# Kernel tuning notes

Measured on AMD Instinct MI355X. Metric: run time of the kernel, lower is better.

## Reference

```python
"""Hybrid decoder block: Hymba-style meta tokens, Conformer macaron SwiGLU FFNs, and a
Griffin-style gated parallel merge of two token mixers (Conformer convolution module and
S5 diagonal complex state-space layer).

Inputs:  x (BATCH, SEQ, D_MODEL) float32 plus learned parameters (per-layer tensors carry
         a leading DEPTH axis; meta tokens and final norm are shared).
Output:  (BATCH, SEQ, D_MODEL); the 16 meta-token positions are dropped.
All mixing is causal: the depthwise convolution is left-padded and the SSM is a forward scan.
"""
import math
import jax, jax.numpy as jnp
from jax import lax

D_MODEL = 1024
BATCH = 4
SEQ = 4096
DEPTH = 1

N_META = 16
D_FF = 2816
D_CONV = 512
CONV_WIDTH = 31
D_SSM = 512
SSM_GROUP = 16
N_SSM_GROUPS = D_SSM // SSM_GROUP
SSM_STATE = 64
N_BRANCHES = 2
D_IN = 2 * D_CONV + D_SSM + N_BRANCHES * D_MODEL
DT_MIN = 1e-3
DT_MAX = 1e-1
EPS = 1e-6


def rms_norm(x, g):
    xf = x.astype(jnp.float32)
    y = xf * lax.rsqrt(jnp.mean(xf * xf, axis=-1, keepdims=True) + EPS)
    return (y * g.astype(jnp.float32)).astype(x.dtype)


def swiglu_ffn(x, w1, w3, w2):
    return (jax.nn.silu(x @ w1) * (x @ w3)) @ w2


def conformer_conv_branch(a, dw, dw_b, ln_g, ln_b, w_proj):
    """a: (B, L, 2*D_CONV) pointwise-projected input -> (B, L, D_MODEL)."""
    v, g = jnp.split(a, 2, axis=-1)
    z = v * jax.nn.sigmoid(g)
    z = lax.conv_general_dilated(
        z, dw[:, None, :].astype(z.dtype), window_strides=(1,),
        padding=((CONV_WIDTH - 1, 0),),
        dimension_numbers=("NWC", "WIO", "NWC"),
        feature_group_count=D_CONV) + dw_b
    zf = z.astype(jnp.float32)
    mu = jnp.mean(zf, axis=-1, keepdims=True)
    var = jnp.mean(jnp.square(zf - mu), axis=-1, keepdims=True)
    zf = (zf - mu) * lax.rsqrt(var + EPS) * ln_g.astype(jnp.float32) + ln_b.astype(jnp.float32)
    z = jax.nn.silu(zf).astype(a.dtype)
    return z @ w_proj


def s5_branch(u, lam_re, lam_im, log_dt, b_re, b_im, c_re, c_im, d_skip, w_v, w_g):
    """u: (B, L, D_SSM) -> (B, L, D_MODEL). Grouped MIMO complex-diagonal SSM, ZOH, then GLU."""
    bsz, seq_len, _ = u.shape
    uf = u.astype(jnp.float32).reshape(bsz, seq_len, N_SSM_GROUPS, SSM_GROUP)
    lam = lax.complex(lam_re.astype(jnp.float32), lam_im.astype(jnp.float32))
    dt = jnp.exp(log_dt.astype(jnp.float32))[:, None]
    lam_bar = jnp.exp(lam * dt)
    b = lax.complex(b_re.astype(jnp.float32), b_im.astype(jnp.float32))
    b_bar = ((lam_bar - 1.0) / lam)[..., None] * b
    bu = jnp.einsum("blgh,gph->blgp", uf.astype(jnp.complex64), b_bar)
    a = jnp.broadcast_to(lam_bar, bu.shape)

    def combine(e1, e2):
        a1, s1 = e1
        a2, s2 = e2
        return a1 * a2, a2 * s1 + s2

    _, states = lax.associative_scan(combine, (a, bu), axis=1)
    c = lax.complex(c_re.astype(jnp.float32), c_im.astype(jnp.float32))
    y = jnp.einsum("blgp,ghp->blgh", states, c).real \
        + d_skip.astype(jnp.float32).reshape(N_SSM_GROUPS, SSM_GROUP) * uf
    y = jax.nn.gelu(y.reshape(bsz, seq_len, D_SSM)).astype(u.dtype)
    return (y @ w_v) * jax.nn.sigmoid(y @ w_g)


def setup_inputs(seed: int = 0) -> dict:
    key = jax.random.key(seed)
    ks = jax.random.split(key, 32)
    f32 = jnp.float32
    nrm = lambda k, shape, scale: jax.random.normal(k, shape, f32) * scale
    gain = lambda k, shape: 1.0 + 0.02 * jax.random.normal(k, shape, f32)
    G, P, H = N_SSM_GROUPS, SSM_STATE, SSM_GROUP
    n_idx = jnp.arange(P, dtype=f32)
    return {
        "x": nrm(ks[0], (BATCH, SEQ, D_MODEL), 1.0),
        "meta_tokens": nrm(ks[1], (N_META, D_MODEL), 1.0),
        "ffn1_norm": gain(ks[2], (DEPTH, D_MODEL)),
        "ffn1_w1": nrm(ks[3], (DEPTH, D_MODEL, D_FF), D_MODEL ** -0.5),
        "ffn1_w3": nrm(ks[4], (DEPTH, D_MODEL, D_FF), D_MODEL ** -0.5),
        "ffn1_w2": nrm(ks[5], (DEPTH, D_FF, D_MODEL), D_FF ** -0.5),
        "mix_norm": gain(ks[6], (DEPTH, D_MODEL)),
        "w_in": nrm(ks[7], (DEPTH, D_MODEL, D_IN), D_MODEL ** -0.5),
        "b_gate": nrm(ks[8], (DEPTH, N_BRANCHES * D_MODEL), 0.01),
        "conv_dw": nrm(ks[9], (DEPTH, CONV_WIDTH, D_CONV), CONV_WIDTH ** -0.5),
        "conv_dw_b": nrm(ks[10], (DEPTH, D_CONV), 0.01),
        "conv_ln_g": gain(ks[11], (DEPTH, D_CONV)),
        "conv_ln_b": nrm(ks[12], (DEPTH, D_CONV), 0.01),
        "conv_proj": nrm(ks[13], (DEPTH, D_CONV, D_MODEL), D_CONV ** -0.5),
        "ssm_lam_re": -0.5 + 0.01 * jax.random.normal(ks[14], (DEPTH, G, P), f32),
        "ssm_lam_im": math.pi * n_idx + 0.01 * jax.random.normal(ks[15], (DEPTH, G, P), f32),
        "ssm_log_dt": jax.random.uniform(ks[16], (DEPTH, G), f32,
                                         minval=math.log(DT_MIN), maxval=math.log(DT_MAX)),
        "ssm_b_re": nrm(ks[17], (DEPTH, G, P, H), (2.0 * H) ** -0.5),
        "ssm_b_im": nrm(ks[18], (DEPTH, G, P, H), (2.0 * H) ** -0.5),
        "ssm_c_re": nrm(ks[19], (DEPTH, G, H, P), (2.0 * P) ** -0.5),
        "ssm_c_im": nrm(ks[20], (DEPTH, G, H, P), (2.0 * P) ** -0.5),
        "ssm_d": nrm(ks[21], (DEPTH, D_SSM), 1.0),
        "ssm_w_v": nrm(ks[22], (DEPTH, D_SSM, D_MODEL), D_SSM ** -0.5),
        "ssm_w_g": nrm(ks[23], (DEPTH, D_SSM, D_MODEL), D_SSM ** -0.5),
        "w_out": nrm(ks[24], (DEPTH, D_MODEL, D_MODEL), D_MODEL ** -0.5),
        "ffn2_norm": gain(ks[25], (DEPTH, D_MODEL)),
        "ffn2_w1": nrm(ks[26], (DEPTH, D_MODEL, D_FF), D_MODEL ** -0.5),
        "ffn2_w3": nrm(ks[27], (DEPTH, D_MODEL, D_FF), D_MODEL ** -0.5),
        "ffn2_w2": nrm(ks[28], (DEPTH, D_FF, D_MODEL), D_FF ** -0.5),
        "final_norm": gain(ks[29], (D_MODEL,)),
    }


def reference(x, meta_tokens, ffn1_norm, ffn1_w1, ffn1_w3, ffn1_w2, mix_norm, w_in, b_gate,
              conv_dw, conv_dw_b, conv_ln_g, conv_ln_b, conv_proj,
              ssm_lam_re, ssm_lam_im, ssm_log_dt, ssm_b_re, ssm_b_im, ssm_c_re, ssm_c_im,
              ssm_d, ssm_w_v, ssm_w_g, w_out, ffn2_norm, ffn2_w1, ffn2_w3, ffn2_w2, final_norm):
    bsz = x.shape[0]
    meta = jnp.broadcast_to(meta_tokens[None].astype(x.dtype), (bsz, N_META, D_MODEL))
    h = jnp.concatenate([meta, x], axis=1)
    for l in range(DEPTH):
        h = h + 0.5 * swiglu_ffn(rms_norm(h, ffn1_norm[l]), ffn1_w1[l], ffn1_w3[l], ffn1_w2[l])
        u = rms_norm(h, mix_norm[l])
        proj = u @ w_in[l]
        conv_in, ssm_in, gate_in = jnp.split(proj, [2 * D_CONV, 2 * D_CONV + D_SSM], axis=-1)
        y_conv = conformer_conv_branch(conv_in, conv_dw[l], conv_dw_b[l], conv_ln_g[l],
                                       conv_ln_b[l], conv_proj[l])
        y_ssm = s5_branch(ssm_in, ssm_lam_re[l], ssm_lam_im[l], ssm_log_dt[l], ssm_b_re[l],
                          ssm_b_im[l], ssm_c_re[l], ssm_c_im[l], ssm_d[l], ssm_w_v[l], ssm_w_g[l])
        g_conv, g_ssm = jnp.split(jax.nn.sigmoid(gate_in + b_gate[l]), 2, axis=-1)
        h = h + (g_conv * y_conv + g_ssm * y_ssm) @ w_out[l]
        h = h + 0.5 * swiglu_ffn(rms_norm(h, ffn2_norm[l]), ffn2_w1[l], ffn2_w3[l], ffn2_w2[l])
    h = rms_norm(h, final_norm)
    return h[:, N_META:]
```

## Files before the change

### kernel.hip

```cpp
#include <hip/hip_runtime.h>
#include <cstdio>
#include <cstdint>

#ifndef MK_N_LAUNCHES
#define MK_N_LAUNCHES 1
#endif
#ifndef DUPK
#define DUPK -1
#endif

__device__ __forceinline__ int lane_id_opaque() { int l; asm volatile("v_mbcnt_lo_u32_b32 %0, -1, 0\n\tv_mbcnt_hi_u32_b32 %0, -1, %0" : "=v"(l)); return l; }
namespace pg8 {
#define PG8_LAS __attribute__((address_space(3)))
typedef unsigned short bf16_t;
typedef short bf16x8 __attribute__((ext_vector_type(8)));
typedef float f32x4 __attribute__((ext_vector_type(4)));
typedef unsigned u32x4 __attribute__((ext_vector_type(4)));
constexpr int BM = 256, BK = 64, HALF = 128, HTB = HALF * BK * 2, STAGE_BYTES = 8 * HTB, NXCD = 8, WGM = 8;

__host__ __device__ __forceinline__ int lds_byte(int r, int c) { const int st = (r >> 4) * 2 + (c >> 5), rr = r & 15, cc = c & 31, ob = rr * 64 + cc * 2; return st * 1024 + (ob ^ (((ob >> 9) & 1) << 5)); }
__host__ __device__ __forceinline__ void stage_rc(int b, int& R, int& C) { const int st = b / 1024, sb = b % 1024, swz = sb ^ (((sb >> 9) & 1) << 5); R = (st >> 1) * 16 + swz / 64; C = (st & 1) * 32 + (swz % 64) / 2; }
__host__ __device__ __forceinline__ int perm32(int rho) { const int n = rho >> 4, i = rho & 15; return 8 * (i >> 2) + 4 * n + (i & 3); }

struct Unit { int pm, pn, kind; const char* A; const char* B; };
// ... 372 lines not shown
                    float uu[8]; unpack8(*(const v4u*)(UX + ((size_t)(g * (NCH + 1) + b * 256 + r) * UXK + tt * 16 + h0)), uu);
                    f32x4 o0, o1;
#pragma unroll
                    for (int j = 0; j < 4; ++j) { o0[j] = fgelu_tanh(acc[ai][bj][m][0][j] + d0[j] * uu[j]); o1[j] = fgelu_tanh(acc[ai][bj][m][1][j] + d1[j] * uu[4 + j]); }
                    *(v4u*)(Y + ((size_t)(b * SEQ + r * 16 + tt) * DSSM + g * 16 + h0)) = pack8(o0, o1); }
                asm volatile("" ::: "memory"); }
    }
};
struct EpiMerge {
    const bf16* G; bf16* MC; bf16* MG;
    __device__ __forceinline__ void operator()(const f32x4 (&acc)[2][2][4][2], const Unit& u, int wr, int wc) const {
        const int lane_ = lane_id_opaque(), fr = lane_ & 15, fq = lane_ >> 4;
        const int row0 = u.pm * 256 + wr * 64 + fr;
        if (u.kind == 0) {
#pragma unroll
            for (int ai = 0; ai < 2; ++ai)
#pragma unroll
                for (int m = 0; m < 4; ++m) { const int row = row0 + ai * 128 + m * 16;
#pragma unroll
                    for (int bj = 0; bj < 2; ++bj) { const int c = u.pn * 256 + bj * 128 + wc * 32 + 8 * fq;
                        float gg[8]; unpack8(*(const v4u*)(G + (size_t)row * 2048 + c), gg); f32x4 o0, o1;
#pragma unroll
                        for (int j = 0; j < 4; ++j) { o0[j] = gg[j] * acc[ai][bj][m][0][j]; o1[j] = gg[4 + j] * acc[ai][bj][m][1][j]; }
                        *(v4u*)(MC + (size_t)row * D + c) = pack8(o0, o1); } }
        } else {
            const int c = u.pn * 256 + (u.kind - 1) * 128 + wc * 32 + 8 * fq;
#pragma unroll
            for (int ai = 0; ai < 2; ++ai)
#pragma unroll
                for (int m = 0; m < 4; ++m) { const int row = row0 + ai * 128 + m * 16;
                    float gg[8], mc[8]; unpack8(*(const v4u*)(G + (size_t)row * 2048 + D + c), gg); unpack8(*(const v4u*)(MC + (size_t)row * D + c), mc); f32x4 o0, o1;
#pragma unroll
                    for (int j = 0; j < 4; ++j) { o0[j] = mc[j] + gg[j] * (acc[ai][0][m][0][j] * fsigmoid(acc[ai][1][m][0][j])); o1[j] = mc[4 + j] + gg[4 + j] * (acc[ai][0][m][1][j] * fsigmoid(acc[ai][1][m][1][j])); }
                    *(v4u*)(MG + (size_t)row * D + c) = pack8(o0, o1); }
        }
    }
};
struct SsmOrder {
    int G, c; const char* UX; const char* BS2;
    __device__ __forceinline__ bool next(int i, Unit& u) const { const int L = i * G + c; if (L >= BATCH * NG) return false; const int b = L / NG, g = L % NG; u.pm = b; u.pn = g; u.kind = 0;
        u.A = UX + ((size_t)(g * (NCH + 1) + b * 256) * UXK) * 2; u.B = BS2 + (size_t)g * 256 * UXK * 2; return true; }
    __device__ __forceinline__ void a_ready(const Unit&) const {}
    __device__ __forceinline__ void done(const Unit&) const {}
};
struct MergeOrder {
    int G, c; const char* ZC; const char* Y; const char* WCAT;
    __device__ __forceinline__ bool next(int i, Unit& u) const { int pm, pn; const int su = i / 3, k = i - 3 * su; if (!pg8::static_tile(su, G, c, M / 256, D / 256, pm, pn)) return false; u.pm = pm; u.pn = pn; u.kind = k;
        u.A = (k == 0 ? ZC : Y) + (size_t)pm * 256 * 512 * 2; u.B = WCAT + (size_t)(k == 0 ? pn * 256 : 1024 + (2 * pn + k - 1) * 256) * 512 * 2; return true; }
    __device__ __forceinline__ void a_ready(const Unit&) const {}
    __device__ __forceinline__ void done(const Unit& u) const { if (u.kind == 0) asm volatile("s_waitcnt vmcnt(0)" ::: "memory"); }
};

__device__ __forceinline__ void p0_transpose_item(const float* W, int K, int N, bf16* WT, const float* gain, LAS float* scr, int k0, int n0, int drow0, int lane) {
    float v[32];
    const float* src = W + (size_t)(k0 + (lane >> 5)) * N + n0 + (lane & 31);
#pragma unroll
    for (int i = 0; i < 32; ++i) v[i] = src[(size_t)(2 * i) * N];
#pragma unroll
    for (int i = 0; i < 32; ++i) scr[(2 * i + (lane >> 5)) * 33 + (lane & 31)] = v[i];
    LDS_WAIT(); asm volatile("" ::: "memory");
    const int c = lane & 7;
    f32x4 g0 = (f32x4){1.f, 1.f, 1.f, 1.f}, g1 = g0; if (gain) { g0 = *(const f32x4*)(gain + k0 + 8 * c); g1 = *(const f32x4*)(gain + k0 + 8 * c + 4); }
#pragma unroll
    for (int j = 0; j < 4; ++j) { const int n = (lane >> 3) + 8 * j; const LAS float* s = scr + (8 * c) * 33 + n;
        v4u o; o.x = pk2(s[0 * 33] * g0[0], s[1 * 33] * g0[1]); o.y = pk2(s[2 * 33] * g0[2], s[3 * 33] * g0[3]); o.z = pk2(s[4 * 33] * g1[0], s[5 * 33] * g1[1]); o.w = pk2(s[6 * 33] * g1[2], s[7 * 33] * g1[3]);
        *(GAS v4u*)(WT + (size_t)(drow0 + n) * K + k0 + 8 * c) = o; }
    LDS_WAIT(); asm volatile("" ::: "memory");
}
__device__ __forceinline__ int glu_row(int n) { return 256 * (n >> 7) + (n & 127); }

constexpr int I_UP = (D / 64) * (DFF / 32), I_DN = (DFF / 64) * (D / 32), I_INP = (D / 64) * (DIN / 32), I_CP = (DCONV / 64) * (D / 32), I_WO = (D / 64) * (D / 32);
constexpr int T_W13A = 2 * I_UP, T_W2A = T_W13A + I_DN, T_WIN = T_W2A + I_INP, T_WCAT = T_WIN + 3 * I_CP, T_WOUT = T_WCAT + I_WO, T_W13B = T_WOUT + 2 * I_UP, T_W2B = T_W13B + I_DN;
__device__ __forceinline__ void weight_item(const Args& args, unsigned char* ws, LAS float* scr, int it, int lane) {
    if (it < T_W13A || (it >= T_WOUT && it < T_W13B)) { const bool second = it >= T_WOUT; int r = it - (second ? T_WOUT : 0); const int which = r / I_UP; r -= which * I_UP; const int nblk = DFF / 32, k0 = 64 * (r / nblk), n0 = 32 * (r % nblk);
        const float* W = second ? (which ? args.in[I_F2W3] : args.in[I_F2W1]) : (which ? args.in[I_F1W3] : args.in[I_F1W1]);
        p0_transpose_item(W, D, DFF, (bf16*)(ws + (second ? WS_W13B : WS_W13A)), second ? args.in[I_F2N] : args.in[I_F1N], scr, k0, n0, glu_row(n0) + which * 128, lane); return; }
    if (it < T_W2A || it >= T_W13B) { const bool second = it >= T_W13B; const int r = it - (second ? T_W13B : T_W13A); const int nblk = D / 32, k0 = 64 * (r / nblk), n0 = 32 * (r % nblk);
        p0_transpose_item(second ? args.in[I_F2W2] : args.in[I_F1W2], DFF, D, (bf16*)(ws + (second ? WS_W2B : WS_W2A)), nullptr, scr, k0, n0, n0, lane); return; }
    if (it < T_WIN) { const int r = it - T_W2A; const int nblk = DIN / 32, k0 = 64 * (r / nblk), n0 = 32 * (r % nblk);
        const int dr = n0 < 512 ? glu_row(n0) : n0 < 1024 ? glu_row(n0 - 512) + 128 : n0;
        p0_transpose_item(args.in[I_WIN], D, DIN, (bf16*)(ws + WS_WIN), args.in[I_MIXN], scr, k0, n0, dr, lane); return; }
    if (it < T_WCAT) { int r = it - T_WIN; const int which = r / I_CP; r -= which * I_CP; const int nblk = D / 32, k0 = 64 * (r / nblk), n0 = 32 * (r % nblk);
        const int dr = which == 0 ? n0 : 1024 + glu_row(n0) + (which == 2 ? 128 : 0);
        p0_transpose_item(which == 0 ? args.in[I_CPROJ] : which == 1 ? args.in[I_WV] : args.in[I_WG], DCONV, D, (bf16*)(ws + WS_WCAT), nullptr, scr, k0, n0, dr, lane); return; }
    { const int r = it - T_WCAT; const int nblk = D / 32, k0 = 64 * (r / nblk), n0 = 32 * (r % nblk); p0_transpose_item(args.in[I_WOUT], D, D, (bf16*)(ws + WS_WOUT), nullptr, scr, k0, n0, n0, lane); }
}

__device__ __forceinline__ void ssm_prep_job(Frame& F, const Args& args, int g) {
    LAS f32x2* lamP = (LAS f32x2*)(F.lds + RING_OFF);
    LAS f32x2* Bb = lamP + 17 * 64;
    LAS f32x2* Cc = Bb + 64 * 16;
    LAS float* Kk = (LAS float*)(Cc + 16 * 64);
    const float* lam_re = args.in[I_LRE]; const float* lam_im = args.in[I_LIM]; const float* log_dt = args.in[I_LDT];
    const float* b_re = args.in[I_BRE]; const float* b_im = args.in[I_BIM]; const float* c_re = args.in[I_CRE]; const float* c_im = args.in[I_CIM];
    const int tid = F.tid;
    const float dt = expf(log_dt[g]);
    if (tid < 64) { const int p = tid; const float a = lam_re[g * PS + p] * dt, bb = lam_im[g * PS + p] * dt, ea = expf(a), sb = sinf(bb), cb = cosf(bb);
        const float lx = ea * cb, ly = ea * sb; float px = 1.f, py = 0.f;
        for (int k = 0; k <= 16; ++k) { lamP[k * 64 + p] = (f32x2){px, py}; const float nx = px * lx - py * ly, ny = px * ly + py * lx; px = nx; py = ny; } }
    for (int i = tid; i < 1024; i += 512) { const int p = i >> 4;
        const float lr = lam_re[g * PS + p], li = lam_im[g * PS + p], a = lr * dt, bb = li * dt, ea = expf(a), sb = sinf(bb), cb = cosf(bb), sh = sinf(0.5f * bb);
        const float nr = expm1f(a) * cb - 2.f * sh * sh, ni = ea * sb, den = 1.f / (lr * lr + li * li), fr_ = (nr * lr + ni * li) * den, fi_ = (ni * lr - nr * li) * den;
        const float br = b_re[(size_t)g * 1024 + i], bi = b_im[(size_t)g * 1024 + i];
        Bb[i] = (f32x2){fr_ * br - fi_ * bi, fr_ * bi + fi_ * br};
        Cc[i] = (f32x2){c_re[(size_t)g * 1024 + i], c_im[(size_t)g * 1024 + i]}; }
    __syncthreads();
    for (int o = tid; o < 4096; o += 512) { const int k = o >> 8, h = (o >> 4) & 15, hp = o & 15; float s = 0.f;
        for (int p = 0; p < 64; ++p) { const f32x2 c = Cc[h * 64 + p], l = lamP[k * 64 + p], b = Bb[p * 16 + hp]; const float tr = l.x * b.x - l.y * b.y, ti = l.x * b.y + l.y * b.x; s += c.x * tr - c.y * ti; }
        Kk[o] = s; }
    __syncthreads();
    GAS unsigned* bs2 = (GAS unsigned*)(F.ws + WS_BS2) + (size_t)g * 256 * (UXK / 2);
    for (int i = tid; i < 256 * (UXK / 2); i += 512) { const int n = i / (UXK / 2), kp = (i % (UXK / 2)) * 2, t = n >> 4, h = n & 15; float v0, v1;
        if (kp < 256) { const int s = kp >> 4, hp = kp & 15; const bool on = s <= t; const int kb = (((t - s) & 15) << 8) + (h << 4) + hp; v0 = on ? Kk[kb] : 0.f; v1 = on ? Kk[kb + 1] : 0.f; }
        else { const int p = (kp - 256) >> 1; const f32x2 c = Cc[h * 64 + p], l = lamP[(t + 1) * 64 + p]; v0 = c.x * l.x - c.y * l.y; v1 = -(c.x * l.y + c.y * l.x); }
        bs2[i] = pk2(v0, v1); }
    GAS unsigned* wsi = (GAS unsigned*)(F.ws + WS_WSI) + (size_t)g * 128 * 128;
    for (int i = tid; i < 128 * 128; i += 512) { const int n = i >> 7, kp = (i & 127) * 2, p = n >> 1, c = n & 1, s = kp >> 4, h = kp & 15;
        const f32x2 l = lamP[(15 - s) * 64 + p], b0 = Bb[p * 16 + h], b1 = Bb[p * 16 + h + 1];
        const float v0 = c ? (l.x * b0.y + l.y * b0.x) : (l.x * b0.x - l.y * b0.y), v1 = c ? (l.x * b1.y + l.y * b1.x) : (l.x * b1.x - l.y * b1.y);
        wsi[i] = pk2(v0, v1); }
    if (tid < 64) ((GAS f32x2*)(F.ws + WS_LAMC))[g * 64 + tid] = lamP[16 * 64 + tid];
    __syncthreads();
}

template <int NS, bool NORM, class Fn>
__device__ __forceinline__ void meta_job(Frame& F, const float* A, int K, const bf16* Bt0, const bf16* Bt1, const Fn& fn) {
    LAS float* red = (LAS float*)(F.lds + RING_OFF);
    LAS float* rsc = red + 8 * 16 * 32;
    const int lane = F.lane, w = F.wave, fr = lane & 15, fq = lane >> 4;
    if (NORM) {
#pragma unroll
        for (int rr = 0; rr < 2; ++rr) { const int row = 2 * w + rr; float s = 0.f; for (int c = lane; c < D; c += 64) { const float v = A[(size_t)row * K + c]; s += v * v; } s = wave_sum(s); if (lane == 0) rsc[row] = 1.0f / sqrtf(s * (1.0f / D) + EPS); }
    } else if (F.tid < 16) rsc[F.tid] = 1.f;
    f32x4 acc[NS];
#pragma unroll
    for (int s = 0; s < NS; ++s) acc[s] = (f32x4){0.f, 0.f, 0.f, 0.f};
    const int kw = K / 8, kbase = w * kw;
#pragma unroll 4
    for (int k = kbase; k < kbase + kw; k += 32) {
        const f32x4 a0 = *(const f32x4*)(A + (size_t)fr * K + k + 8 * fq), a1 = *(const f32x4*)(A + (size_t)fr * K + k + 8 * fq + 4);
        const v4u ap = pack8(a0, a1); const bf16x8 af = __builtin_bit_cast(bf16x8, ap);
#pragma unroll
        for (int s = 0; s < NS; ++s) { const bf16x8 bf = *(const bf16x8*)((s == 0 ? Bt0 : Bt1) + (size_t)fr * K + k + 8 * fq); acc[s] = __builtin_amdgcn_mfma_f32_16x16x32_bf16(bf, af, acc[s], 0, 0, 0); } }
#pragma unroll
    for (int s = 0; s < NS; ++s) *(LAS f32x4*)(red + (w * 16 + fr) * 32 + s * 16 + 4 * fq) = acc[s];
    __syncthreads();
    if (F.tid < 256) { const int rr = F.tid >> 4, j = F.tid & 15; float v0 = 0.f, v1 = 0.f;
#pragma unroll
        for (int ww = 0; ww < 8; ++ww) { v0 += red[(ww * 16 + rr) * 32 + j]; if (NS > 1) v1 += red[(ww * 16 + rr) * 32 + 16 + j]; }
        const float sc = rsc[rr]; fn(rr, j, v0 * sc, v1 * sc); }
    __syncthreads();
}

__device__ __forceinline__ void ssm_statein_job(Frame& F, int g, int cb) {
    const int lane = F.lane, w = F.wave, fr = lane & 15, fq = lane >> 4;
    const bf16* UX = (const bf16*)(F.ws + WS_UX); const bf16* Wb = (const bf16*)(F.ws + WS_WSI) + (size_t)g * 128 * 256;
    float* S = (float*)(F.ws + WS_S);
    const int ci0 = 256 * cb + 32 * w;
    const bf16* Ab = UX + (size_t)(g * (NCH + 1) + ci0) * UXK;
    f32x4 acc[2][8];
#pragma unroll
    for (int mt = 0; mt < 2; ++mt)
#pragma unroll
        for (int nt = 0; nt < 8; ++nt) acc[mt][nt] = (f32x4){0.f, 0.f, 0.f, 0.f};
#pragma unroll 2
    for (int ks = 0; ks < 8; ++ks) { bf16x8 a[2], b[8];
#pragma unroll
        for (int mt = 0; mt < 2; ++mt) a[mt] = *(const bf16x8*)(Ab + (size_t)(16 * mt + fr) * UXK + 32 * ks + 8 * fq);
#pragma unroll
        for (int nt = 0; nt < 8; ++nt) b[nt] = *(const bf16x8*)(Wb + (size_t)(16 * nt + fr) * 256 + 32 * ks + 8 * fq);
#pragma unroll
        for (int mt = 0; mt < 2; ++mt)
#pragma unroll
            for (int nt = 0; nt < 8; ++nt) acc[mt][nt] = __builtin_amdgcn_mfma_f32_16x16x32_bf16(b[nt], a[mt], acc[mt][nt], 0, 0, 0); }
#pragma unroll
    for (int mt = 0; mt < 2; ++mt)
#pragma unroll
        for (int nt = 0; nt < 8; ++nt) *(f32x4*)(S + ((size_t)(ci0 + 16 * mt + fr) * NG + g) * 128 + 16 * nt + 4 * fq) = acc[mt][nt];
    if (cb == 0 && w == 0) {
        const bf16* Am = UX + (size_t)(g * (NCH + 1) + NCH) * UXK; f32x4 am[8];
#pragma unroll
        for (int nt = 0; nt < 8; ++nt) am[nt] = (f32x4){0.f, 0.f, 0.f, 0.f};
#pragma unroll 2
        for (int ks = 0; ks < 8; ++ks) { const bf16x8 a = *(const bf16x8*)(Am + 32 * ks + 8 * fq);
#pragma unroll
            for (int nt = 0; nt < 8; ++nt) { const bf16x8 b = *(const bf16x8*)(Wb + (size_t)(16 * nt + fr) * 256 + 32 * ks + 8 * fq); am[nt] = __builtin_amdgcn_mfma_f32_16x16x32_bf16(b, a, am[nt], 0, 0, 0); } }
        if (fr == 0) {
#pragma unroll
            for (int nt = 0; nt < 8; ++nt) *(f32x4*)((float*)(F.ws + WS_SMETA) + g * 128 + 16 * nt + 4 * fq) = am[nt]; }
    }
}

__device__ __forceinline__ void conv_job(Frame& F, const Args& args, int jt) {
    LAS unsigned char* zs = F.lds + RING_OFF;
    LAS float* cs = (LAS float*)(F.lds + RING_OFF + 62 * 1024);
    const bf16* Z = (const bf16*)(F.ws + WS_Z); bf16* ZC = (bf16*)(F.ws + WS_ZC);
    const int tid = F.tid, row0 = 32 * jt, b = row0 / SEQ, t0 = row0 % SEQ;
    for (int i = tid; i < 62 * 64; i += 512) { const int ri = i >> 6, cb = (i & 63) * 16, ti = t0 - 30 + ri; v4u v = (v4u){0u, 0u, 0u, 0u};
        if (ti >= 0) v = *(const v4u*)((const char*)Z + (size_t)(b * SEQ + ti) * 1024 + cb);
        else if (ti >= -NMETA) v = *(const v4u*)((const char*)Z + (size_t)(M + NMETA + ti) * 1024 + cb);
        *(LAS v4u*)(zs + ri * 1024 + cb) = v; }
    const int cp = tid & 255, th = tid >> 8;
    const float* dw = args.in[I_DW]; f32x2 wgt[CWID];
#pragma unroll
    for (int k = 0; k < CWID; ++k) wgt[k] = *(const f32x2*)(dw + k * DCONV + 2 * cp);
    const f32x2 bias = *(const f32x2*)(args.in[I_DWB] + 2 * cp);
    __syncthreads();
#pragma unroll 1
    for (int hf = 0; hf < 2; ++hf) {
        f32x2 acc[8];
#pragma unroll
        for (int t = 0; t < 8; ++t) acc[t] = bias;
        const LAS unsigned char* zb = zs + (16 * th + 8 * hf) * 1024 + 4 * cp;
#pragma unroll
        for (int i = 0; i < 38; ++i) { const unsigned zz = *(const LAS unsigned*)(zb + i * 1024); const float z0 = bf2f(zz & 0xffffu), z1 = bf2f(zz >> 16);
#pragma unroll
            for (int t = 0; t < 8; ++t) { const int k = i - t; if (k >= 0 && k < CWID) { acc[t].x += wgt[k].x * z0; acc[t].y += wgt[k].y * z1; } } }
#pragma unroll
        for (int t = 0; t < 8; ++t) *(LAS f32x2*)(cs + (16 * th + 8 * hf + t) * 512 + 2 * cp) = acc[t];
    }
    __syncthreads();
    const int lane = F.lane, w = F.wave;
    const f32x4 g0 = *(const f32x4*)(args.in[I_LNG] + 4 * lane), g1 = *(const f32x4*)(args.in[I_LNG] + 256 + 4 * lane), b0 = *(const f32x4*)(args.in[I_LNB] + 4 * lane), b1 = *(const f32x4*)(args.in[I_LNB] + 256 + 4 * lane);
#pragma unroll
    for (int q = 0; q < 4; ++q) { const int t = 4 * w + q; const f32x4 x0 = *(const LAS f32x4*)(cs + t * 512 + 4 * lane), x1 = *(const LAS f32x4*)(cs + t * 512 + 256 + 4 * lane);
        const float mu = wave_sum((x0[0] + x0[1]) + (x0[2] + x0[3]) + (x1[0] + x1[1]) + (x1[2] + x1[3])) * (1.f / DCONV);
        const f32x4 d0 = x0 - mu, d1 = x1 - mu;
        const float var = wave_sum((d0[0] * d0[0] + d0[1] * d0[1]) + (d0[2] * d0[2] + d0[3] * d0[3]) + (d1[0] * d1[0] + d1[1] * d1[1]) + (d1[2] * d1[2] + d1[3] * d1[3])) * (1.f / DCONV);
        const float rstd = 1.0f / sqrtf(var + EPS); f32x4 o0 = d0 * rstd * g0 + b0, o1 = d1 * rstd * g1 + b1;
#pragma unroll
        for (int j = 0; j < 4; ++j) { o0[j] = fsilu(o0[j]); o1[j] = fsilu(o1[j]); }
        bf16* zr = ZC + (size_t)(row0 + t) * DCONV;
        *(v2u*)(zr + 4 * lane) = (v2u){cvt_pk_bf16(o0[0], o0[1]), cvt_pk_bf16(o0[2], o0[3])}; *(v2u*)(zr + 256 + 4 * lane) = (v2u){cvt_pk_bf16(o1[0], o1[1]), cvt_pk_bf16(o1[2], o1[3])}; }
    __syncthreads();
}

__device__ __forceinline__ void ssm_scan_job(Frame& F, int b, int g) {
    LAS f32x2* Sl = (LAS f32x2*)(F.lds + RING_OFF);
    const float* S = (const float*)(F.ws + WS_S); bf16* UX = (bf16*)(F.ws + WS_UX);
    const int lane = F.lane, w = F.wave;
#pragma unroll 8
    for (int i = 0; i < 32; ++i) { const int ci = 32 * w + i; Sl[ci * 64 + lane] = *(const f32x2*)(S + ((size_t)(b * 256 + ci) * NG + g) * 128 + 2 * lane); }
    __syncthreads();
    if (w == 0) { const f32x2 lc = ((const f32x2*)(F.ws + WS_LAMC))[g * 64 + lane]; f32x2 x = *(const f32x2*)((const float*)(F.ws + WS_SMETA) + g * 128 + 2 * lane);
        unsigned* xp = (unsigned*)(UX + (size_t)(g * (NCH + 1) + b * 256) * UXK + 256) + lane;
#pragma unroll 8
        for (int ci = 0; ci < 256; ++ci) { xp[(size_t)ci * (UXK / 2)] = pk2(x.x, x.y); const f32x2 s = Sl[ci * 64 + lane]; const float nx = lc.x * x.x - lc.y * x.y + s.x, ny = lc.x * x.y + lc.y * x.x + s.y; x.x = nx; x.y = ny; }
        VM_WAIT(); }
    __syncthreads();
}

__global__ void __launch_bounds__(NWAVES * 64, 2) hyb_fwd(Args args) {
    extern __shared__ __attribute__((aligned(16))) unsigned char lds[];
    Frame F;
    F.lds = (LAS unsigned char*)lds; F.MISC = (volatile LAS unsigned*)(F.lds + MISC_OFF);
    F.wave = __builtin_amdgcn_readfirstlane((int)threadIdx.x >> 6); F.lane = lane_id_opaque(); F.tid = F.wave * 64 + F.lane;
    F.G = gridDim.x; { const int bx = blockIdx.x; F.vcu = (F.G % 8 == 0) ? (bx % 8) * (F.G / 8) + bx / 8 : bx; }
    F.ws = args.ws; F.out = args.out; F.ctl = (gu32*)(args.ws + WS_CTL);
    for (int u = F.tid; u < (LDS_BYTES - LDSCTL_OFF) / 4; u += NWAVES * 64) ((LAS unsigned*)(F.lds + LDSCTL_OFF))[u] = 0u;
    __syncthreads();
    const int bli = (N_LAUNCHES == PER_PHASE) ? 0 : args.li;
    XcdBarrier bar; bar.bar = (unsigned*)(F.ctl + CW_BAR) + bli * XCD_BAR_WORDS; bar.x = 0; bar.st = nullptr;
    if (N_LAUNCHES != PER_PHASE) bar = xcd_barrier_post((unsigned*)(F.ctl + CW_BAR) + bli * XCD_BAR_WORDS, F.MISC + 8);
    const int lo = args.ph_lo, hi = args.ph_hi;
#ifndef PHMASK
#define PHMASK 0x7ff
#endif
#define IN(k) (((PHMASK >> (k)) & 1) && lo <= (k) && (k) < hi)
#define SEAM(k) do { if (IN(k) && IN((k) + 1)) xcd_barrier(bar); F.lane = lane_id_opaque(); F.tid = F.wave * 64 + F.lane; } while (0)
    unsigned char* ws = F.ws;
    bf16* W13A = (bf16*)(ws + WS_W13A); bf16* W2A = (bf16*)(ws + WS_W2A); bf16* WIN = (bf16*)(ws + WS_WIN); bf16* WCAT = (bf16*)(ws + WS_WCAT); bf16* WOUT = (bf16*)(ws + WS_WOUT);
    bf16* W13B = (bf16*)(ws + WS_W13B); bf16* W2B = (bf16*)(ws + WS_W2B);
    bf16* AB = (bf16*)(ws + WS_AB); bf16* H1B = (bf16*)(ws + WS_H1); bf16* H2B = (bf16*)(ws + WS_H1 + 32 * MiB); bf16* HID = (bf16*)(ws + WS_HID);
    bf16* Zb = (bf16*)(ws + WS_Z); bf16* UXb = (bf16*)(ws + WS_UX); bf16* ZCb = (bf16*)(ws + WS_ZC); bf16* Yb = (bf16*)(ws + WS_Y); bf16* MCb = (bf16*)(ws + WS_MC);
    float* SS0 = (float*)(ws + WS_SS0); float* SS1 = SS0 + M; float* SS2 = SS1 + M; float* SS3 = SS2 + M;
    float* HIDM = (float*)(ws + WS_HIDM); float* H1M = (float*)(ws + WS_H1M); float* SSD = (float*)(ws + WS_SSD);
    bf16* Gb = (bf16*)F.out;
    const int bx = (int)blockIdx.x;
    const int gw = F.vcu * NWAVES + F.wave, NGW = F.G * NWAVES;
    const int lb = bx - F.G / 2;
    const int lgw = lb * NWAVES + F.wave, NLGW = (F.G - F.G / 2) * NWAVES;

    if (IN(0)) {
        LAS float* scr = (LAS float*)(F.lds + RING_OFF + F.wave * 16384);
        for (int it = gw; it < T_W13A; it += NGW) weight_item(args, ws, scr, it, F.lane);
        for (int m = gw; m < M; m += NGW) { const GAS f32x4* xr = (const GAS f32x4*)(args.in[I_X] + (size_t)m * D) + F.lane; f32x4 v[4]; float s = 0.f;
#pragma unroll
            for (int j = 0; j < 4; ++j) { v[j] = xr[64 * j]; s += (v[j].x * v[j].x + v[j].y * v[j].y) + (v[j].z * v[j].z + v[j].w * v[j].w); }
            s = wave_sum(s);
            GAS v2u* o8 = (GAS v2u*)(AB + (size_t)m * D) + F.lane;
#pragma unroll
            for (int j = 0; j < 4; ++j) o8[64 * j] = (v2u){pk2(v[j].x, v[j].y), pk2(v[j].z, v[j].w)};
            if (F.lane == 0) { SS0[m] = s; SS1[m] = 0.f; SS2[m] = 0.f; SS3[m] = 0.f; } }
    }
    SEAM(0);
    if (IN(1)) {
        pg8::Gemm g{D, D, D}; pg8::GridOrder S{M / 256, 2 * DFF / 256, F.G, bx, (const char*)AB, (const char*)W13A, (size_t)256 * D * 2, (size_t)256 * D * 2};
        EpiSwiglu E{HID, SS0};
        pg8::gemm_phase(F.lds + RING_OFF, F.wave, g, S, E);
        if (lb >= 0) {
            F.lane = lane_id_opaque(); F.tid = F.wave * 64 + F.lane;
            if (lb < NG) ssm_prep_job(F, args, lb);
            for (int j = lb; j < DFF / 16; j += F.G - F.G / 2) { float* hm = HIDM; const int c0 = 16 * j; const bf16* b0 = W13A + (size_t)glu_row(c0) * D;
                meta_job<2, true>(F, args.in[I_META], D, b0, b0 + (size_t)128 * D, [=](int r, int jj, float a, float b) { hm[r * DFF + c0 + jj] = fsilu(a) * b; }); }
            LAS float* scr = (LAS float*)(F.lds + RING_OFF + F.wave * 16384);
            for (int it = T_W13A + lgw; it < T_WIN; it += NLGW) weight_item(args, ws, scr, it, F.lane);
        }
    }
    SEAM(1);
    if (IN(2)) {
        pg8::Gemm g{DFF, DFF, DFF}; pg8::GridOrder S{M / 256, D / 256, F.G, bx, (const char*)HID, (const char*)W2A, (size_t)256 * DFF * 2, (size_t)256 * DFF * 2};
        EpiResid<false> E{args.in[I_X], H1B, (args.dupk == 2) ? SSD : SS1, 0.5f};
        pg8::gemm_phase(F.lds + RING_OFF, F.wave, g, S, E);
        F.lane = lane_id_opaque(); F.tid = F.wave * 64 + F.lane;
        for (int j = bx; j < D / 16; j += F.G) { float* hm = H1M; const float* mt = args.in[I_META]; const int c0 = 16 * j;
            meta_job<1, false>(F, HIDM, DFF, W2A + (size_t)c0 * DFF, nullptr, [=](int r, int jj, float a, float) { hm[r * D + c0 + jj] = mt[r * D + c0 + jj] + 0.5f * a; }); }
    }
    SEAM(2);
    if (IN(3)) {
        pg8::Gemm g{D, D, D}; pg8::GridOrder S{M / 256, DIN / 256, F.G, bx, (const char*)H1B, (const char*)WIN, (size_t)256 * D * 2, (size_t)256 * D * 2};
        EpiMix E{SS1, Zb, UXb, Gb, args.in[I_BGATE]};
        pg8::gemm_phase(F.lds + RING_OFF, F.wave, g, S, E);
        if (lb >= 0) {
            F.lane = lane_id_opaque(); F.tid = F.wave * 64 + F.lane;
            for (int j = lb; j < 64; j += F.G - F.G / 2) {
                if (j < 32) { bf16* zz = Zb; const int c0 = 16 * j; const bf16* b0 = WIN + (size_t)glu_row(c0) * D;
                    meta_job<2, true>(F, H1M, D, b0, b0 + (size_t)128 * D, [=](int r, int jj, float a, float b) { zz[(size_t)(M + r) * DCONV + c0 + jj] = (bf16)f2bf(a * fsigmoid(b)); });
                } else { bf16* ux = UXb; const int gg = j - 32;
                    meta_job<1, true>(F, H1M, D, WIN + (size_t)(1024 + 16 * gg) * D, nullptr, [=](int r, int jj, float a, float) { ux[(size_t)(gg * (NCH + 1) + NCH) * UXK + r * 16 + jj] = (bf16)f2bf(a); }); }
            }
            LAS float* scr = (LAS float*)(F.lds + RING_OFF + F.wave * 16384);
            for (int it = T_WIN + lgw; it < T_W2B; it += NLGW) weight_item(args, ws, scr, it, F.lane);
        }
    }
    SEAM(3);
    if (IN(4)) {
        if (bx < 128) ssm_statein_job(F, bx & 31, bx >> 5);
        asm volatile("" ::: "memory");
        for (int j = bx; j < 512; j += F.G) conv_job(F, args, j);
    }
    SEAM(4);
    if (IN(5)) {
        if (bx < BATCH * NG) ssm_scan_job(F, bx / NG, bx % NG);
        pg8::Gemm g{UXK, UXK, UXK}; SsmOrder S{F.G >= BATCH * NG ? F.G : BATCH * NG, bx, (const char*)UXb, (const char*)(ws + WS_BS2)};
        EpiSsmY E{UXb, args.in[I_SD], Yb};
        pg8::gemm_phase(F.lds + RING_OFF, F.wave, g, S, E);
    }
    SEAM(5);
    if (IN(6)) {
        pg8::Gemm g{512, 512, 512}; MergeOrder S{F.G, bx, (const char*)ZCb, (const char*)Yb, (const char*)WCAT};
        EpiMerge E{Gb, MCb, AB};
        pg8::gemm_phase(F.lds + RING_OFF, F.wave, g, S, E);
    }
    SEAM(6);
    if (IN(7)) {
        pg8::Gemm g{D, D, D}; pg8::GridOrder S{M / 256, D / 256, F.G, bx, (const char*)AB, (const char*)WOUT, (size_t)256 * D * 2, (size_t)256 * D * 2};
        EpiResid<true> E{H1B, H2B, (args.dupk == 7) ? SSD : SS2, 1.0f};
        pg8::gemm_phase(F.lds + RING_OFF, F.wave, g, S, E);
    }
    SEAM(7);
    if (IN(8)) {
        pg8::Gemm g{D, D, D}; pg8::GridOrder S{M / 256, 2 * DFF / 256, F.G, bx, (const char*)H2B, (const char*)W13B, (size_t)256 * D * 2, (size_t)256 * D * 2};
        EpiSwiglu E{HID, SS2};
        pg8::gemm_phase(F.lds + RING_OFF, F.wave, g, S, E);
    }
    SEAM(8);
    if (IN(9)) {
        pg8::Gemm g{DFF, DFF, DFF}; pg8::GridOrder S{M / 256, D / 256, F.G, bx, (const char*)HID, (const char*)W2B, (size_t)256 * DFF * 2, (size_t)256 * DFF * 2};
        const bool dup9 = args.dupk == 9;
        EpiFinal E{H2B, F.out, dup9 ? SSD : SS3, (unsigned*)(F.ctl + CW_FIN) + (dup9 ? 64 * 64 : 0), args.in[I_FINN], 0.5f};
        pg8::gemm_phase(F.lds + RING_OFF, F.wave, g, S, E);
    }
#undef IN
#undef SEAM
}

extern "C" void kernel_launch(void* const* d_in, const int* in_sizes, int n_in, void* d_out, int out_size, void* d_ws, size_t ws_size, hipStream_t stream) {
    static int grid = 0;
    if (grid == 0) {
        if (n_in != 30 || in_sizes[0] != M * D || out_size != M * D || ws_size < WS_END) { fprintf(stderr, "kernel_launch: unexpected problem shape (n_in %d, in0 %d, out %d, ws %zu); nothing launched\n", n_in, n_in > 0 ? in_sizes[0] : -1, out_size, ws_size); grid = -1; return; }
        int dev = 0, cus = 0, per_cu = 0;
        if (hipGetDevice(&dev) != hipSuccess || hipDeviceGetAttribute(&cus, hipDeviceAttributeMultiprocessorCount, dev) != hipSuccess) { grid = -1; return; }
        if (hipFuncSetAttribute((const void*)hyb_fwd, hipFuncAttributeMaxDynamicSharedMemorySize, LDS_BYTES) != hipSuccess) { fprintf(stderr, "kernel_launch: hipFuncSetAttribute failed\n"); grid = -1; return; }
        if (hipOccupancyMaxActiveBlocksPerMultiprocessor(&per_cu, (const void*)hyb_fwd, NWAVES * 64, LDS_BYTES) != hipSuccess || per_cu < 1)
            fprintf(stderr, "kernel_launch: note: occupancy query reports %d workgroups per CU\n", per_cu);
        (void)hipGetLastError();
        grid = cus;
    }
    if (grid < 0) return;
    if (hipMemsetAsync((char*)d_ws + WS_CTL, 0, CTL_ZERO_BYTES, stream) != hipSuccess) { fprintf(stderr, "kernel_launch: hipMemsetAsync failed\n"); return; }
    Args a{};
    for (int i = 0; i < 30; ++i) a.in[i] = (const float*)d_in[i];
    a.out = (float*)d_out; a.ws = (unsigned char*)d_ws;
    constexpr int NL = (DUPK >= 0) ? 2 : N_LAUNCHES;
    for (int li = 0; li < NL; ++li) {
        if (DUPK >= 0) { a.ph_lo = li == 0 ? 0 : DUPK; a.ph_hi = li == 0 ? DUPK + 1 : PER_PHASE; a.dupk = li == 0 ? DUPK : -1; }
        else { a.ph_lo = (N_LAUNCHES == PER_PHASE) ? li : 0; a.ph_hi = (N_LAUNCHES == PER_PHASE) ? li + 1 : PER_PHASE; a.dupk = -1; }
        a.li = li;
        hipLaunchKernelGGL(hyb_fwd, dim3(grid), dim3(NWAVES * 64), LDS_BYTES, stream, a);
        const hipError_t le = hipPeekAtLastError();
        if (le != hipSuccess) { fprintf(stderr, "kernel_launch: launch %d failed: %s\n", li, hipGetErrorName(le)); break; }
    }
}
```

Measured before the change: 943.8 us.

## Fuse SSM state-input GEMM, scan and output GEMM into one phase beside conv

Merges the SSM state-input MFMA job, the chunk scan, and the SSM output GEMM into one per-(batch,group) block job. The state contributions now stay in LDS instead of going through a global workspace, and the per-group weight is staged in LDS with padding. The remaining blocks run the depthwise conv jobs at the same time, which removes one grid-wide barrier phase. The conv loader also batches its global loads into registers before writing them to LDS. The risk is load imbalance: the SSM work is now confined to 128 blocks while the other blocks handle conv.

```diff
diff --git a/kernel.hip b/kernel.hip
--- a/kernel.hip
+++ b/kernel.hip
@@ -548,43 +548,53 @@
     __syncthreads();
 }
 
-__device__ __forceinline__ void ssm_statein_job(Frame& F, int g, int cb) {
-    const int lane = F.lane, w = F.wave, fr = lane & 15, fq = lane >> 4;
-    const bf16* UX = (const bf16*)(F.ws + WS_UX); const bf16* Wb = (const bf16*)(F.ws + WS_WSI) + (size_t)g * 128 * 256;
-    float* S = (float*)(F.ws + WS_S);
-    const int ci0 = 256 * cb + 32 * w;
-    const bf16* Ab = UX + (size_t)(g * (NCH + 1) + ci0) * UXK;
-    f32x4 acc[2][8];
+constexpr int WSI_PITCH = 528;
+constexpr int SMETA_OFF = LDSCTL_OFF + 1024;
+__device__ __forceinline__ void ssm_pre_job(Frame& F, int b, int g) {
+    const int lane = F.lane, w = F.wave, tid = F.tid, fr = lane & 15, fq = lane >> 4;
+    LAS unsigned char* Bl = F.lds + RING_OFF;
+    LAS f32x2* Sl = (LAS f32x2*)(F.lds + RING_OFF);
+    LAS float* smeta = (LAS float*)(F.lds + SMETA_OFF);
+    bf16* UX = (bf16*)(F.ws + WS_UX); const bf16* Wg = (const bf16*)(F.ws + WS_WSI) + (size_t)g * 128 * 256;
+    { v4u v[8];
+#pragma unroll
+      for (int i = 0; i < 8; ++i) { const int idx = tid + 512 * i; v[i] = *(const v4u*)(Wg + (size_t)(idx >> 5) * 256 + (idx & 31) * 8); }
+#pragma unroll
+      for (int i = 0; i < 8; ++i) { const int idx = tid + 512 * i; *(LAS v4u*)(Bl + (idx >> 5) * WSI_PITCH + (idx & 31) * 16) = v[i]; } }
+    const bf16* Ab = UX + (size_t)(g * (NCH + 1) + 256 * b + 32 * w) * UXK;
+    bf16x8 a[2][8], am[8];
 #pragma unroll
     for (int mt = 0; mt < 2; ++mt)
 #pragma unroll
-        for (int nt = 0; nt < 8; ++nt) acc[mt][nt] = (f32x4){0.f, 0.f, 0.f, 0.f};
-#pragma unroll 2
-    for (int ks = 0; ks < 8; ++ks) { bf16x8 a[2], b[8];
-#pragma unroll
-        for (int mt = 0; mt < 2; ++mt) a[mt] = *(const bf16x8*)(Ab + (size_t)(16 * mt + fr) * UXK + 32 * ks + 8 * fq);
-#pragma unroll
-        for (int nt = 0; nt < 8; ++nt) b[nt] = *(const bf16x8*)(Wb + (size_t)(16 * nt + fr) * 256 + 32 * ks + 8 * fq);
-#pragma unroll
-        for (int mt = 0; mt < 2; ++mt)
-#pragma unroll
-            for (int nt = 0; nt < 8; ++nt) acc[mt][nt] = __builtin_amdgcn_mfma_f32_16x16x32_bf16(b[nt], a[mt], acc[mt][nt], 0, 0, 0); }
+        for (int ks = 0; ks < 8; ++ks) a[mt][ks] = *(const bf16x8*)(Ab + (size_t)(16 * mt + fr) * UXK + 32 * ks + 8 * fq);
+    if (w == 7) {
+#pragma unroll
+        for (int ks = 0; ks < 8; ++ks) am[ks] = *(const bf16x8*)(UX + (size_t)(g * (NCH + 1) + NCH) * UXK + 32 * ks + 8 * fq); }
+    f32x4 acc[2][8], accm[8];
+#pragma unroll
+    for (int nt = 0; nt < 8; ++nt) { acc[0][nt] = (f32x4){0.f, 0.f, 0.f, 0.f}; acc[1][nt] = acc[0][nt]; accm[nt] = acc[0][nt]; }
+    __syncthreads();
+#pragma unroll
+    for (int ks = 0; ks < 8; ++ks)
+#pragma unroll
+        for (int nt = 0; nt < 8; ++nt) { const bf16x8 bfr = *(const LAS bf16x8*)(Bl + (16 * nt + fr) * WSI_PITCH + (32 * ks + 8 * fq) * 2);
+            acc[0][nt] = __builtin_amdgcn_mfma_f32_16x16x32_bf16(bfr, a[0][ks], acc[0][nt], 0, 0, 0); acc[1][nt] = __builtin_amdgcn_mfma_f32_16x16x32_bf16(bfr, a[1][ks], acc[1][nt], 0, 0, 0);
+            if (w == 7) accm[nt] = __builtin_amdgcn_mfma_f32_16x16x32_bf16(bfr, am[ks], accm[nt], 0, 0, 0); }
+    __syncthreads();
 #pragma unroll
     for (int mt = 0; mt < 2; ++mt)
 #pragma unroll
-        for (int nt = 0; nt < 8; ++nt) *(f32x4*)(S + ((size_t)(ci0 + 16 * mt + fr) * NG + g) * 128 + 16 * nt + 4 * fq) = acc[mt][nt];
-    if (cb == 0 && w == 0) {
-        const bf16* Am = UX + (size_t)(g * (NCH + 1) + NCH) * UXK; f32x4 am[8];
-#pragma unroll
-        for (int nt = 0; nt < 8; ++nt) am[nt] = (f32x4){0.f, 0.f, 0.f, 0.f};
-#pragma unroll 2
-        for (int ks = 0; ks < 8; ++ks) { const bf16x8 a = *(const bf16x8*)(Am + 32 * ks + 8 * fq);
-#pragma unroll
-            for (int nt = 0; nt < 8; ++nt) { const bf16x8 b = *(const bf16x8*)(Wb + (size_t)(16 * nt + fr) * 256 + 32 * ks + 8 * fq); am[nt] = __builtin_amdgcn_mfma_f32_16x16x32_bf16(b, a, am[nt], 0, 0, 0); } }
-        if (fr == 0) {
-#pragma unroll
-            for (int nt = 0; nt < 8; ++nt) *(f32x4*)((float*)(F.ws + WS_SMETA) + g * 128 + 16 * nt + 4 * fq) = am[nt]; }
-    }
+        for (int nt = 0; nt < 8; ++nt) *(LAS f32x4*)(Sl + (32 * w + 16 * mt + fr) * 64 + 8 * nt + 2 * fq) = acc[mt][nt];
+    if (w == 7 && fr == 0) {
+#pragma unroll
+        for (int nt = 0; nt < 8; ++nt) *(LAS f32x4*)(smeta + 16 * nt + 4 * fq) = accm[nt]; }
+    __syncthreads();
+    if (w == 0) { const f32x2 lc = ((const f32x2*)(F.ws + WS_LAMC))[g * 64 + lane]; f32x2 x = *(const LAS f32x2*)(smeta + 2 * lane);
+        unsigned* xp = (unsigned*)(UX + (size_t)(g * (NCH + 1) + b * 256) * UXK + 256) + lane;
+#pragma unroll 8
+        for (int ci = 0; ci < 256; ++ci) { xp[(size_t)ci * (UXK / 2)] = cvt_pk_bf16(x.x, x.y); const f32x2 s = Sl[ci * 64 + lane]; const float nx = lc.x * x.x - lc.y * x.y + s.x, ny = lc.x * x.y + lc.y * x.x + s.y; x.x = nx; x.y = ny; }
+        VM_WAIT(); }
+    __syncthreads();
 }
 
 __device__ __forceinline__ void conv_job(Frame& F, const Args& args, int jt) {
@@ -592,10 +602,12 @@
     LAS float* cs = (LAS float*)(F.lds + RING_OFF + 62 * 1024);
     const bf16* Z = (const bf16*)(F.ws + WS_Z); bf16* ZC = (bf16*)(F.ws + WS_ZC);
     const int tid = F.tid, row0 = 32 * jt, b = row0 / SEQ, t0 = row0 % SEQ;
-    for (int i = tid; i < 62 * 64; i += 512) { const int ri = i >> 6, cb = (i & 63) * 16, ti = t0 - 30 + ri; v4u v = (v4u){0u, 0u, 0u, 0u};
-        if (ti >= 0) v = *(const v4u*)((const char*)Z + (size_t)(b * SEQ + ti) * 1024 + cb);
-        else if (ti >= -NMETA) v = *(const v4u*)((const char*)Z + (size_t)(M + NMETA + ti) * 1024 + cb);
-        *(LAS v4u*)(zs + ri * 1024 + cb) = v; }
+    { v4u v[8];
+#pragma unroll
+      for (int it = 0; it < 8; ++it) { const int i = tid + 512 * it, ri = i >> 6, cb = (i & 63) * 16, ti = t0 - 30 + ri; v[it] = (v4u){0u, 0u, 0u, 0u};
+          if (i < 62 * 64) { if (ti >= 0) v[it] = *(const v4u*)((const char*)Z + (size_t)(b * SEQ + ti) * 1024 + cb); else if (ti >= -NMETA) v[it] = *(const v4u*)((const char*)Z + (size_t)(M + NMETA + ti) * 1024 + cb); } }
+#pragma unroll
+      for (int it = 0; it < 8; ++it) { const int i = tid + 512 * it; if (i < 62 * 64) *(LAS v4u*)(zs + (i >> 6) * 1024 + (i & 63) * 16) = v[it]; } }
     const int cp = tid & 255, th = tid >> 8;
     const float* dw = args.in[I_DW]; f32x2 wgt[CWID];
 #pragma unroll
@@ -628,21 +640,6 @@
         for (int j = 0; j < 4; ++j) { o0[j] = fsilu(o0[j]); o1[j] = fsilu(o1[j]); }
         bf16* zr = ZC + (size_t)(row0 + t) * DCONV;
         *(v2u*)(zr + 4 * lane) = (v2u){cvt_pk_bf16(o0[0], o0[1]), cvt_pk_bf16(o0[2], o0[3])}; *(v2u*)(zr + 256 + 4 * lane) = (v2u){cvt_pk_bf16(o1[0], o1[1]), cvt_pk_bf16(o1[2], o1[3])}; }
-    __syncthreads();
-}
-
-__device__ __forceinline__ void ssm_scan_job(Frame& F, int b, int g) {
-    LAS f32x2* Sl = (LAS f32x2*)(F.lds + RING_OFF);
-    const float* S = (const float*)(F.ws + WS_S); bf16* UX = (bf16*)(F.ws + WS_UX);
-    const int lane = F.lane, w = F.wave;
-#pragma unroll 8
-    for (int i = 0; i < 32; ++i) { const int ci = 32 * w + i; Sl[ci * 64 + lane] = *(const f32x2*)(S + ((size_t)(b * 256 + ci) * NG + g) * 128 + 2 * lane); }
-    __syncthreads();
-    if (w == 0) { const f32x2 lc = ((const f32x2*)(F.ws + WS_LAMC))[g * 64 + lane]; f32x2 x = *(const f32x2*)((const float*)(F.ws + WS_SMETA) + g * 128 + 2 * lane);
-        unsigned* xp = (unsigned*)(UX + (size_t)(g * (NCH + 1) + b * 256) * UXK + 256) + lane;
-#pragma unroll 8
-        for (int ci = 0; ci < 256; ++ci) { xp[(size_t)ci * (UXK / 2)] = pk2(x.x, x.y); const f32x2 s = Sl[ci * 64 + lane]; const float nx = lc.x * x.x - lc.y * x.y + s.x, ny = lc.x * x.y + lc.y * x.x + s.y; x.x = nx; x.y = ny; }
-        VM_WAIT(); }
     __syncthreads();
 }
 
@@ -731,18 +728,16 @@
     }
     SEAM(3);
     if (IN(4)) {
-        if (bx < 128) ssm_statein_job(F, bx & 31, bx >> 5);
-        asm volatile("" ::: "memory");
-        for (int j = bx; j < 512; j += F.G) conv_job(F, args, j);
+        if (bx < BATCH * NG) {
+            ssm_pre_job(F, bx / NG, bx % NG);
+            pg8::Gemm g{UXK, UXK, UXK}; SsmOrder S{1 << 20, bx, (const char*)UXb, (const char*)(ws + WS_BS2)};
+            EpiSsmY E{UXb, args.in[I_SD], Yb};
+            pg8::gemm_phase(F.lds + RING_OFF, F.wave, g, S, E);
+        } else {
+            for (int j = bx - BATCH * NG; j < 512; j += F.G - BATCH * NG) conv_job(F, args, j);
+        }
     }
     SEAM(4);
-    if (IN(5)) {
-        if (bx < BATCH * NG) ssm_scan_job(F, bx / NG, bx % NG);
-        pg8::Gemm g{UXK, UXK, UXK}; SsmOrder S{F.G >= BATCH * NG ? F.G : BATCH * NG, bx, (const char*)UXb, (const char*)(ws + WS_BS2)};
-        EpiSsmY E{UXb, args.in[I_SD], Yb};
-        pg8::gemm_phase(F.lds + RING_OFF, F.wave, g, S, E);
-    }
-    SEAM(5);
     if (IN(6)) {
         pg8::Gemm g{512, 512, 512}; MergeOrder S{F.G, bx, (const char*)ZCb, (const char*)Yb, (const char*)WCAT};
         EpiMerge E{Gb, MCb, AB};
```

New measurement: 901.5 us. 4.5% less time.
